# Optimization experiments

Measured on AMD Instinct MI355X. Metric: run time of the kernel, lower is better.

Reference implementation:

```python
"""Hybrid bidirectional encoder trunk: DEPTH layers, each = [adaLN-modulated RMSNorm -> parallel token mixers
(differential attention with ALiBi | bidirectional HGRN2 | bidirectional GLA) -> per-branch D_MODEL projections merged
by per-channel sigmoid gates -> output projection -> gated residual] then [adaLN-modulated RMSNorm -> squared-ReLU MLP
-> gated residual]; final RMSNorm.

Inputs:  x (BATCH, SEQ, D_MODEL) float32, c (BATCH, D_MODEL) float32 conditioning vector, plus stacked per-layer params.
Output:  (BATCH, SEQ, D_MODEL).
"""
import math
import jax, jax.numpy as jnp
from jax import lax
import numpy as np

D_MODEL = 1024
BATCH = 32
SEQ = 2048
DEPTH = 4

DA_HEADS = 4
DA_HEAD_DIM = 64
DA_V_DIM = 2 * DA_HEAD_DIM
DA_QK_WIDTH = DA_HEADS * 2 * DA_HEAD_DIM
DA_WIDTH = DA_HEADS * DA_V_DIM
Q_BLOCK = 128
HB_HEADS = 4
HB_HEAD_DIM = 64
HB_WIDTH = HB_HEADS * HB_HEAD_DIM
MAX_NEG_LOGIT = 80.0
GC_HEADS = 4
GC_KEY_DIM = 32
GC_VAL_DIM = 64
GC_KEY_WIDTH = GC_HEADS * GC_KEY_DIM
GC_WIDTH = GC_HEADS * GC_VAL_DIM
GC_GATE_RANK = 16
GC_GATE_NORMALIZER = 16.0
CHUNK = 64
N_BRANCH = 3
D_FF = 4 * D_MODEL
N_MOD = 6
EPS = 1e-6

IN_SIZES = (DA_QK_WIDTH, DA_QK_WIDTH, DA_WIDTH,
            HB_WIDTH, HB_WIDTH, HB_WIDTH, HB_WIDTH, HB_WIDTH,
            GC_KEY_WIDTH, GC_KEY_WIDTH, GC_WIDTH, GC_WIDTH,
            GC_GATE_RANK, GC_GATE_RANK,
            N_BRANCH * D_MODEL)
D_IN = (2 * DA_QK_WIDTH + DA_WIDTH + 5 * HB_WIDTH + 2 * GC_KEY_WIDTH + 2 * GC_WIDTH
        + 2 * GC_GATE_RANK + N_BRANCH * D_MODEL)


def rms_norm(x, g):
    xf = x.astype(jnp.float32)
    y = xf * lax.rsqrt(jnp.mean(xf * xf, axis=-1, keepdims=True) + EPS)
    return (y * g.astype(jnp.float32)).astype(x.dtype)


def split_cols(t, sizes):
    offs = np.cumsum(sizes)[:-1].tolist()
    return jnp.split(t, offs, axis=-1)


def to_heads(t, n_heads):
    b, s, w = t.shape
    return t.reshape(b, s, n_heads, w // n_heads).transpose(0, 2, 1, 3)


def from_heads(t):
    b, n, s, h = t.shape
    return t.transpose(0, 2, 1, 3).reshape(b, s, n * h)


def alibi_slopes(n):
    return jnp.array([2.0 ** (-8.0 * (i + 1) / n) for i in range(n)], dtype=jnp.float32)


def diff_attention(q, k, v, lam, slopes):
    """q, k: (B,H,2,S,d); v: (B,H,S,2d). Returns (softmax1 - lam*softmax2) @ v, (B,H,S,2d).
    Both maps carry the symmetric ALiBi penalty -m_h*|t-s|; queries are swept in Q_BLOCK blocks."""
    b, h, _, s, d = q.shape
    nb = s // Q_BLOCK
    scale = d ** -0.5
    q_blocks = jnp.moveaxis(q.reshape(b, h, 2, nb, Q_BLOCK, d), 3, 0)
    starts = jnp.arange(nb, dtype=jnp.int32) * Q_BLOCK
    key_pos = jnp.arange(s, dtype=jnp.int32)

    def one_block(args):
        qb, start = args
        scores = jnp.einsum('bhiqd,bhikd->bhiqk', qb, k).astype(jnp.float32) * scale
        q_pos = start + jnp.arange(Q_BLOCK, dtype=jnp.int32)
        dist = jnp.abs(q_pos[:, None] - key_pos[None, :]).astype(jnp.float32)
        scores = scores - slopes[:, None, None, None] * dist
        p = jax.nn.softmax(scores, axis=-1)
        w = p[:, :, 0] - lam * p[:, :, 1]
        return jnp.einsum('bhqk,bhkv->bhqv', w.astype(v.dtype), v)

    out = lax.map(one_block, (q_blocks, starts))
    return jnp.moveaxis(out, 0, 2).reshape(b, h, s, v.shape[-1])


def chunk_scan(q, k, v, log_a):
    """Gated linear recurrence S_t = diag(a_t) S_{t-1} + k_t v_t^T, o_t = S_t^T q_t, in chunkwise form.
    q, k, log_a: (B,H,S,dk); v: (B,H,S,dv). Returns (B,H,S,dv) float32."""
    b, h, s, dk = q.shape
    dv = v.shape[-1]
    nc = s // CHUNK

    def to_chunks(t):
        return jnp.moveaxis(t.astype(jnp.float32).reshape(b, h, nc, CHUNK, t.shape[-1]), 2, 0)

    causal_in_chunk = jnp.tril(jnp.ones((CHUNK, CHUNK), dtype=bool))[:, :, None]

    def step(state, inp):
        qc, kc, vc, ac = inp
        cum = jnp.cumsum(ac, axis=2)
        o_inter = jnp.einsum('bhtk,bhkv->bhtv', qc * jnp.exp(cum), state)
        diff = cum[:, :, :, None, :] - cum[:, :, None, :, :]
        decay = jnp.where(causal_in_chunk, jnp.exp(jnp.where(causal_in_chunk, diff, 0.0)), 0.0)
        scores = jnp.einsum('bhtk,bhsk,bhtsk->bhts', qc, kc, decay)
        o_intra = jnp.einsum('bhts,bhsv->bhtv', scores, vc)
        last = cum[:, :, -1:, :]
        new_state = jnp.exp(last[:, :, 0, :])[..., None] * state + jnp.einsum(
            'bhsk,bhsv->bhkv', kc * jnp.exp(last - cum), vc)
        return new_state, o_inter + o_intra

    state0 = jnp.zeros((b, h, dk, dv), jnp.float32)
    _, o = lax.scan(step, state0, (to_chunks(q), to_chunks(k), to_chunks(v), to_chunks(log_a)))
    return jnp.moveaxis(o, 0, 2).reshape(b, h, s, dv)


def bidir_scan(q, k_fwd, k_bwd, v, la_fwd, la_bwd):
    """Forward scan + backward scan (separate decays / keys per direction), summed."""
    flip = lambda t: jnp.flip(t, axis=2)
    fwd = chunk_scan(q, k_fwd, v, la_fwd)
    bwd = flip(chunk_scan(flip(q), flip(k_bwd), flip(v), flip(la_bwd)))
    return (fwd + bwd).astype(q.dtype)


def mixer_diff_attn(q_cols, k_cols, v_cols, lam_params, subln_g, layer_idx):
    b, s, _ = q_cols.shape

    def qk_heads(t):
        return t.reshape(b, s, DA_HEADS, 2, DA_HEAD_DIM).transpose(0, 2, 3, 1, 4)

    q = qk_heads(q_cols)
    k = qk_heads(k_cols)
    v = to_heads(v_cols, DA_HEADS)
    lam_init = 0.8 - 0.6 * math.exp(-0.3 * layer_idx)
    lp = lam_params.astype(jnp.float32)
    lam = jnp.exp(jnp.sum(lp[0] * lp[1])) - jnp.exp(jnp.sum(lp[2] * lp[3])) + lam_init
    o = diff_attention(q, k, v, lam, alibi_slopes(DA_HEADS))
    o = rms_norm(o, subln_g) * (1.0 - lam_init)
    return from_heads(o)


def mixer_hgrn2(q_cols, f_fwd_cols, f_bwd_cols, i_cols, g_cols, lower_bound, norm_g):
    """lower_bound: (2, HB_WIDTH) forget-gate lower bounds (fwd, bwd) for this layer."""
    q = jax.nn.silu(to_heads(q_cols, HB_HEADS)) * HB_HEAD_DIM ** -0.5
    v = to_heads(i_cols, HB_HEADS)

    def forget(cols, lb):
        z = to_heads(cols, HB_HEADS).astype(jnp.float32)
        lbh = lb.reshape(HB_HEADS, 1, HB_HEAD_DIM)
        log_f = jax.nn.log_sigmoid(z) + jnp.log1p(lbh * jnp.exp(jnp.minimum(-z, MAX_NEG_LOGIT)))
        k = (1.0 - lbh) * jax.nn.sigmoid(-z)
        return k, log_f

    k_f, la_f = forget(f_fwd_cols, lower_bound[0])
    k_b, la_b = forget(f_bwd_cols, lower_bound[1])
    o = rms_norm(bidir_scan(q, k_f, k_b, v, la_f, la_b), norm_g)
    return from_heads(o) * jax.nn.silu(g_cols)


def mixer_gla(q_cols, k_cols, v_cols, g_cols, lr_fwd, lr_bwd, gate_w2, gate_b, norm_g):
    q = to_heads(q_cols, GC_HEADS) * GC_KEY_DIM ** -0.5
    k = to_heads(k_cols, GC_HEADS)
    v = to_heads(v_cols, GC_HEADS)

    def log_decay(lr, w2, bias):
        z = (jnp.einsum('bsr,rk->bsk', lr, w2) + bias).astype(jnp.float32)
        return to_heads(jax.nn.log_sigmoid(z) / GC_GATE_NORMALIZER, GC_HEADS)

    la_f = log_decay(lr_fwd, gate_w2[0], gate_b[0])
    la_b = log_decay(lr_bwd, gate_w2[1], gate_b[1])
    o = rms_norm(bidir_scan(q, k, k, v, la_f, la_b), norm_g)
    return from_heads(o) * jax.nn.silu(g_cols)


def setup_inputs(seed: int = 0) -> dict:
    key = jax.random.key(seed)
    ks = jax.random.split(key, 21)
    nrm = lambda k, shape, scale: jax.random.normal(k, shape, jnp.float32) * scale
    gain = lambda k, shape: 1.0 + 0.05 * jax.random.normal(k, shape, jnp.float32)
    return {
        "x": nrm(ks[0], (BATCH, SEQ, D_MODEL), 1.0),
        "c": nrm(ks[1], (BATCH, D_MODEL), 1.0),
        "ada_w": nrm(ks[2], (DEPTH, D_MODEL, N_MOD * D_MODEL), 0.5 * D_MODEL ** -0.5),
        "ada_b": nrm(ks[3], (DEPTH, N_MOD * D_MODEL), 0.02),
        "norm_mix_g": gain(ks[4], (DEPTH, D_MODEL)),
        "norm_mlp_g": gain(ks[5], (DEPTH, D_MODEL)),
        "w_in": nrm(ks[6], (DEPTH, D_MODEL, D_IN), D_MODEL ** -0.5),
        "diff_lambda": nrm(ks[7], (DEPTH, 4, DA_HEAD_DIM), 0.1),
        "diff_subln_g": gain(ks[8], (DEPTH, DA_V_DIM)),
        "hgrn_lb_logits": nrm(ks[9], (DEPTH, 2, HB_WIDTH), 0.1),
        "hgrn_norm_g": gain(ks[10], (DEPTH, HB_HEAD_DIM)),
        "gla_gate_w2": nrm(ks[11], (DEPTH, 2, GC_GATE_RANK, GC_KEY_WIDTH), GC_GATE_RANK ** -0.5),
        "gla_gate_b": nrm(ks[12], (DEPTH, 2, GC_KEY_WIDTH), 0.1),
        "gla_norm_g": gain(ks[13], (DEPTH, GC_VAL_DIM)),
        "w_up_a": nrm(ks[14], (DEPTH, DA_WIDTH, D_MODEL), DA_WIDTH ** -0.5),
        "w_up_b": nrm(ks[15], (DEPTH, HB_WIDTH, D_MODEL), HB_WIDTH ** -0.5),
        "w_up_c": nrm(ks[16], (DEPTH, GC_WIDTH, D_MODEL), GC_WIDTH ** -0.5),
        "w_out": nrm(ks[17], (DEPTH, D_MODEL, D_MODEL), D_MODEL ** -0.5),
        "mlp_w1": nrm(ks[18], (DEPTH, D_MODEL, D_FF), D_MODEL ** -0.5),
        "mlp_w2": nrm(ks[19], (DEPTH, D_FF, D_MODEL), D_FF ** -0.5),
        "final_norm_g": gain(ks[20], (D_MODEL,)),
    }


def reference(x, c, ada_w, ada_b, norm_mix_g, norm_mlp_g, w_in, diff_lambda, diff_subln_g,
              hgrn_lb_logits, hgrn_norm_g, gla_gate_w2, gla_gate_b, gla_norm_g,
              w_up_a, w_up_b, w_up_c, w_out, mlp_w1, mlp_w2, final_norm_g):
    lb_w = jax.nn.softmax(hgrn_lb_logits.astype(jnp.float32), axis=0)
    lower_bounds = jnp.cumsum(lb_w, axis=0) - lb_w[0:1]
    cond = jax.nn.silu(c)
    for l in range(DEPTH):
        mod = cond @ ada_w[l] + ada_b[l]
        sh_m, sc_m, gt_m, sh_f, sc_f, gt_f = [t[:, None, :] for t in jnp.split(mod, N_MOD, axis=-1)]

        h = rms_norm(x, norm_mix_g[l]) * (1.0 + sc_m) + sh_m
        proj = jnp.einsum('bsd,de->bse', h, w_in[l])
        (a_q, a_k, a_v, b_q, b_ff, b_fb, b_i, b_g,
         c_q, c_k, c_v, c_g, c_lrf, c_lrb, gates) = split_cols(proj, IN_SIZES)
        o_a = mixer_diff_attn(a_q, a_k, a_v, diff_lambda[l], diff_subln_g[l], l)
        o_b = mixer_hgrn2(b_q, b_ff, b_fb, b_i, b_g, lower_bounds[l], hgrn_norm_g[l])
        o_c = mixer_gla(c_q, c_k, c_v, c_g, c_lrf, c_lrb, gla_gate_w2[l], gla_gate_b[l], gla_norm_g[l])
        g_a, g_b, g_c = jnp.split(jax.nn.sigmoid(gates), N_BRANCH, axis=-1)
        merged = g_a * (o_a @ w_up_a[l]) + g_b * (o_b @ w_up_b[l]) + g_c * (o_c @ w_up_c[l])
        x = x + gt_m * (merged @ w_out[l])

        h = rms_norm(x, norm_mlp_g[l]) * (1.0 + sc_f) + sh_f
        x = x + gt_f * (jnp.square(jax.nn.relu(h @ mlp_w1[l])) @ mlp_w2[l])
    return rms_norm(x, final_norm_g)
```

## Files before the change

### kernel.hip

```cpp
#include <hip/hip_runtime.h>
#include <hip/hip_cooperative_groups.h>
#include <cstdio>
#include <cstdint>
namespace cg = cooperative_groups;

#define LAS __attribute__((address_space(3)))
typedef unsigned short bf16_t;
typedef short bf16x8 __attribute__((ext_vector_type(8)));
typedef float f32x4 __attribute__((ext_vector_type(4)));
typedef float f32x2 __attribute__((ext_vector_type(2)));
typedef float f32x16 __attribute__((ext_vector_type(16)));
typedef unsigned u32x4 __attribute__((ext_vector_type(4)));
typedef short s16x4 __attribute__((ext_vector_type(4)));
typedef unsigned char uchar;

constexpr int D = 1024, SEQ = 2048, BATCH = 32, DEPTH = 4, DIN = 6688, LDP = 6912, DFF = 4096, NMOD = 6;
constexpr int GB = 16, TG = GB * SEQ, NGRP = BATCH / GB;
constexpr int CQ = 0, CK = 512, CV = 1024, BQ = 1536, BFF = 1792, BFB = 2048, BI = 2304, BG = 2560;
constexpr int GQ = 2816, GK = 2944, GV = 3072, GG = 3328, GLF = 3584, GLB = 3600, GATE = 3616;
constexpr float EPS = 1e-6f, LOG2E = 1.4426950408889634f;
constexpr float QSCALE = 0.125f * LOG2E;

constexpr size_t MiB = 1u << 20;
constexpr size_t WS_CTL = 0;
constexpr size_t WS_MOD = 1 * MiB;
constexpr size_t WS_WIN = 4 * MiB;
constexpr size_t WS_WUP = 58 * MiB;
constexpr size_t WS_WOUT = 66 * MiB;
constexpr size_t WS_W1 = 74 * MiB;
constexpr size_t WS_W2 = 106 * MiB;
constexpr size_t WS_HB = 138 * MiB;
constexpr size_t WS_OCAT = 202 * MiB;
constexpr size_t WS_OFWD = 266 * MiB;
constexpr size_t WS_PROJ = 330 * MiB;
constexpr size_t WS_U = WS_PROJ;
constexpr size_t WS_OBWD = 762 * MiB;
constexpr size_t WS_END = 826 * MiB;
constexpr int LDS_BYTES = 148 * 1024;

__device__ __forceinline__ unsigned f2bf(float f) { unsigned u = __builtin_bit_cast(unsigned, f); return (u + 0x7fffu + ((u >> 16) & 1u)) >> 16; }
__device__ __forceinline__ unsigned pk2(float lo, float hi) { return f2bf(lo) | (f2bf(hi) << 16); }
__device__ __forceinline__ float bf2f(bf16_t v) { return __builtin_bit_cast(float, (unsigned)v << 16); }
__device__ __forceinline__ float bflo(unsigned u) { return __builtin_bit_cast(float, u << 16); }
__device__ __forceinline__ float bfhi(unsigned u) { return __builtin_bit_cast(float, u & 0xffff0000u); }
typedef __bf16 bf16x2_t __attribute__((ext_vector_type(2)));
__device__ __forceinline__ unsigned cvt_pk_bf16(float lo, float hi) { f32x2 v = {lo, hi}; bf16x2_t b = __builtin_convertvector(v, bf16x2_t); return __builtin_bit_cast(unsigned, b); }
__device__ __forceinline__ float wave_sum(float v) {
#pragma unroll
    for (int o = 1; o < 64; o <<= 1) v += __shfl_xor(v, o);
    return v;
}
__device__ __forceinline__ int tid_fresh() { int t = threadIdx.x; asm volatile("" : "+v"(t)); return t; }
__device__ __forceinline__ float sigmoidf_(float z) { return 1.f / (1.f + __expf(-z)); }

namespace pg8 {
constexpr int BM = 256, BK = 64, HALF = 128, HTB = HALF * BK * 2, STAGE_BYTES = 8 * HTB, NXCD = 8, WGM = 8;
__host__ __device__ __forceinline__ int lds_byte(int r, int c) { const int st = (r >> 4) * 2 + (c >> 5), rr = r & 15, cc = c & 31, ob = rr * 64 + cc * 2; return st * 1024 + (ob ^ (((ob >> 9) & 1) << 5)); }
__host__ __device__ __forceinline__ void stage_rc(int b, int& R, int& C) { const int st = b / 1024, sb = b % 1024, swz = sb ^ (((sb >> 9) & 1) << 5); R = (st >> 1) * 16 + swz / 64; C = (st & 1) * 32 + (swz % 64) / 2; }
__host__ __device__ __forceinline__ int perm32(int rho) { const int n = rho >> 4, i = rho & 15; return 8 * (i >> 2) + 4 * n + (i & 3); }

struct Unit { int pm, pn, koff, nt, seg; };
struct Gemm { const bf16_t* A; const bf16_t* Bt; int K; };

struct Order {
    int nM, nN, nwg, G, c, nseg, ntfull;
    __device__ void init(int M, int N, int K, int G_, int c_, int nseg_) { nM = M / BM; nN = N / BM; nwg = nM * nN; G = G_; c = c_; nseg = nseg_; ntfull = K / BK; }
    __device__ bool next(int i, Unit& u) const {
        int ti = i, seg = 0;
        if (nseg == 3) { ti = i / 3; seg = i - ti * 3; }
        const long L = (long)ti * G + c; if (L >= nwg) return false;
        int wgid = (int)L; { const int q = nwg / NXCD, r = nwg % NXCD, xcd = wgid % NXCD, off = wgid / NXCD; wgid = (xcd < r ? xcd * (q + 1) : r * (q + 1) + (xcd - r) * q) + off; }
        const int nig = WGM * nN, gid = wgid / nig, fm = gid * WGM, gsz = (nM - fm) < WGM ? (nM - fm) : WGM;
        u.pm = fm + ((wgid % nig) % gsz); u.pn = (wgid % nig) / gsz; u.seg = seg;
        if (nseg == 3) { u.koff = seg == 0 ? 0 : (seg == 1 ? 512 : 768); u.nt = seg == 0 ? 8 : 4; } else { u.koff = 0; u.nt = ntfull; }
        return true;
    }
};

struct EpiProj {
    bf16_t* O;
    __device__ __forceinline__ bool zero_after(const Unit&) const { return true; }
    __device__ __forceinline__ void operator()(f32x4 (&acc)[2][2][4][2], const Unit& u, int wr, int wc, int fr, int fq) const {
        const int row0 = u.pm * BM + wr * 64 + fr, col0 = u.pn * BM + wc * 32 + 8 * fq;
        const float sc = (u.pn < 2) ? QSCALE : 1.f;
#pragma unroll
        for (int ai = 0; ai < 2; ++ai)
#pragma unroll
            for (int m = 0; m < 4; ++m) { bf16_t* rowp = O + (size_t)(row0 + ai * HALF + m * 16) * LDP + col0;
#pragma unroll
                for (int bj = 0; bj < 2; ++bj) { f32x4 v0 = acc[ai][bj][m][0] * sc, v1 = acc[ai][bj][m][1] * sc;
                    u32x4 w; w.x = cvt_pk_bf16(v0[0], v0[1]); w.y = cvt_pk_bf16(v0[2], v0[3]); w.z = cvt_pk_bf16(v1[0], v1[1]); w.w = cvt_pk_bf16(v1[2], v1[3]);
                    *(u32x4*)(rowp + bj * HALF) = w; } }
    }
};
struct EpiRelu2 {
    bf16_t* O;
    __device__ __forceinline__ bool zero_after(const Unit&) const { return true; }
    __device__ __forceinline__ void operator()(f32x4 (&acc)[2][2][4][2], const Unit& u, int wr, int wc, int fr, int fq) const {
        const int row0 = u.pm * BM + wr * 64 + fr, col0 = u.pn * BM + wc * 32 + 8 * fq;
#pragma unroll
        for (int ai = 0; ai < 2; ++ai)
#pragma unroll
            for (int m = 0; m < 4; ++m) { bf16_t* rowp = O + (size_t)(row0 + ai * HALF + m * 16) * DFF + col0;
#pragma unroll
                for (int bj = 0; bj < 2; ++bj) { f32x4 v0 = acc[ai][bj][m][0], v1 = acc[ai][bj][m][1];
#pragma unroll
                    for (int j = 0; j < 4; ++j) { float a = fmaxf(v0[j], 0.f), b = fmaxf(v1[j], 0.f); v0[j] = a * a; v1[j] = b * b; }
                    u32x4 w; w.x = cvt_pk_bf16(v0[0], v0[1]); w.y = cvt_pk_bf16(v0[2], v0[3]); w.z = cvt_pk_bf16(v1[0], v1[1]); w.w = cvt_pk_bf16(v1[2], v1[3]);
                    *(u32x4*)(rowp + bj * HALF) = w; } }
    }
};
struct EpiRes {
    const float* base; float* out; const float* gate;
    __device__ __forceinline__ bool zero_after(const Unit&) const { return true; }
    __device__ __forceinline__ void operator()(f32x4 (&acc)[2][2][4][2], const Unit& u, int wr, int wc, int fr, int fq) const {
// ... 139 lines not shown
#undef PG8_MMA
#undef PG8_WAIT_V
#undef PG8_WAIT_L
#undef PG8_BAR
#undef PG8_SCHED
}
}

__device__ __forceinline__ int crow(int r, int hi) { return (r & 3) + 8 * (r >> 2) + 4 * hi; }
__device__ __forceinline__ s16x4 vtr(const LAS uchar* p) { return __builtin_bit_cast(s16x4, __builtin_amdgcn_ds_read_tr16_b64_v4i16((LAS s16x4*)p)); }
__device__ __forceinline__ float xhalf_max(float m) { auto rr = __builtin_amdgcn_permlane32_swap(__builtin_bit_cast(unsigned, m), __builtin_bit_cast(unsigned, m), false, false); return fmaxf(__builtin_bit_cast(float, rr[0]), __builtin_bit_cast(float, rr[1])); }
__device__ __forceinline__ float xhalf_sum(float m) { auto rr = __builtin_amdgcn_permlane32_swap(__builtin_bit_cast(unsigned, m), __builtin_bit_cast(unsigned, m), false, false); return __builtin_bit_cast(float, rr[0]) + __builtin_bit_cast(float, rr[1]); }

__device__ __forceinline__ void glds16(const void* gsrc, unsigned lds_dst) { unsigned keep;
    asm volatile("s_mov_b32 %0, m0\n\ts_mov_b32 m0, %2\n\ts_nop 0\n\tglobal_load_lds_dwordx4 %1, off\n\ts_mov_b32 m0, %0" : "=&s"(keep) : "v"(gsrc), "s"(lds_dst) : "memory"); }
constexpr int ATT_SLOT = 32768, ATT_WSF = 98304;
__device__ __forceinline__ void attn_unit(LAS uchar* lds, const bf16_t* proj, bf16_t* ocat, int bl, int h, int qb, float lam, float laminit, const float* sg) {
    const int tid = tid_fresh(), lane = tid & 63, r32 = lane & 31, hi = lane >> 5;
    const int wave = __builtin_amdgcn_readfirstlane(tid >> 6), mi = wave >> 2, rb = wave & 3;
    const size_t rowbase = (size_t)bl * SEQ;
    const int q0 = qb * 128 + rb * 32;
    const float m2 = exp2f(-2.f * (float)(h + 1)) * LOG2E;
    bf16x8 qf[4];
    { const bf16_t* qp = proj + (rowbase + q0 + r32) * LDP + CQ + h * 128 + mi * 64 + hi * 8;
#pragma unroll
      for (int d0 = 0; d0 < 4; ++d0) qf[d0] = *(const bf16x8*)(qp + d0 * 16); }
    const bf16_t* ksrc0 = proj + (rowbase + lane) * LDP + CK + h * 128 + wave * 8;
    const bf16_t* ksrc1 = ksrc0 + 64;
    const bf16_t* vsrc0 = proj + (rowbase + 16 * (wave & 3) + (lane >> 2)) * LDP + CV + h * 128 + (wave >> 2) * 32 + (lane & 3) * 8;
    const bf16_t* vsrc1 = vsrc0 + 64;
    const unsigned lds0 = (unsigned)(uintptr_t)lds + (unsigned)wave * 1024u;
#define ATT_ISSUE(t, sb) do { const size_t go_ = (size_t)(t) * 64 * LDP; const unsigned d_ = (unsigned)__builtin_amdgcn_readfirstlane((int)(lds0 + (unsigned)(sb))); \
        glds16(ksrc0 + go_, d_); glds16(ksrc1 + go_, d_ + 8192u); glds16(vsrc0 + go_, d_ + 16384u); glds16(vsrc1 + go_, d_ + 24576u); } while (0)
    LAS float* wsf = (LAS float*)(lds + ATT_WSF) + wave * 64;
    f32x16 o[4];
#pragma unroll
    for (int d = 0; d < 4; ++d)
#pragma unroll
        for (int r = 0; r < 16; ++r) o[d][r] = 0.f;
    float mhat = 0.f;
    f32x16 ol;
#pragma unroll
    for (int r = 0; r < 16; ++r) ol[r] = 0.f;
    const bf16x8 ones = (bf16x8){0x3F80, 0x3F80, 0x3F80, 0x3F80, 0x3F80, 0x3F80, 0x3F80, 0x3F80};
    const int kfo = (mi * 8 + hi) * 1024 + r32 * 16;
    const int vfo = 16384 + ((lane >> 4) & 1) * 32 + (lane & 3) * 8 + (4 * hi + ((lane & 15) >> 2)) * 64;
    ATT_ISSUE(0, 0); ATT_ISSUE(1, ATT_SLOT);
    int slot_c = 0, slot_n = 2 * ATT_SLOT;
    for (int t = 0; t < SEQ / 64; ++t) {
        if (t + 1 < SEQ / 64) asm volatile("s_waitcnt vmcnt(4) lgkmcnt(0)" ::: "memory"); else asm volatile("s_waitcnt vmcnt(0) lgkmcnt(0)" ::: "memory");
        __builtin_amdgcn_s_barrier();
        asm volatile("" ::: "memory");
        if (t + 2 < SEQ / 64) ATT_ISSUE(t + 2, slot_n);
        const LAS uchar* sl = lds + slot_c;
        { const int nx = slot_c + ATT_SLOT; slot_n = slot_c; slot_c = (nx == 3 * ATT_SLOT) ? 0 : nx; }
        const float dq = (float)(q0 + r32 - 64 * t - 4 * hi);
        f32x16 p0, p1;
#pragma unroll
        for (int r = 0; r < 16; ++r) { const float kc = (float)((r & 3) + 8 * (r >> 2));
            p0[r] = __builtin_fmaf(-m2, __builtin_fabsf(dq - kc), -mhat); p1[r] = __builtin_fmaf(-m2, __builtin_fabsf(dq - kc - 32.f), -mhat); }
#pragma unroll
        for (int d0 = 0; d0 < 4; ++d0) {
            const bf16x8 a0 = *(const LAS bf16x8*)(sl + kfo + d0 * 2048), a1 = *(const LAS bf16x8*)(sl + kfo + d0 * 2048 + 512);
            p0 = __builtin_amdgcn_mfma_f32_32x32x16_bf16(a0, qf[d0], p0, 0, 0, 0);
            p1 = __builtin_amdgcn_mfma_f32_32x32x16_bf16(a1, qf[d0], p1, 0, 0, 0); }
        float rm = fmaxf(p0[0], p1[0]);
#pragma unroll
        for (int r = 1; r < 16; ++r) rm = fmaxf(rm, fmaxf(p0[r], p1[r]));
        rm = xhalf_max(rm);
        const bool first = (t == 0);
        if (first || __any(rm > 8.f)) {
            const float dl = first ? rm : fmaxf(rm, 0.f);
            mhat += dl;
#pragma unroll
            for (int r = 0; r < 16; ++r) { p0[r] -= dl; p1[r] -= dl; }
            if (!first) {
                const float f = __builtin_amdgcn_exp2f(-dl);
                if (hi == 0) wsf[r32] = f;
                float fr_[16];
#pragma unroll
                for (int r = 0; r < 16; ++r) fr_[r] = wsf[crow(r, hi)];
#pragma unroll
                for (int d = 0; d < 4; ++d)
#pragma unroll
                    for (int r = 0; r < 16; ++r) o[d][r] *= fr_[r];
#pragma unroll
// ... 57 lines not shown
__device__ __forceinline__ void scan_item(LAS uchar* lds, const bf16_t* proj, float* oraw0, float* oraw1, bf16_t* ocat, unsigned* done, int bl, int h, int dir, const float* lb  ,
                                          const float* normg  , const float* w2  , const float* gbias  ) {
    constexpr int KPW = DK / 8, TB = 32, NS = TB / 16, NR = TB / 8, GS = 4;
    LAS float* sA = (LAS float*)lds;
    LAS float* sK = sA + TB * DK;
    LAS float* sQ = sK + TB * DK;
    LAS float* sV = sQ + TB * DK;
    LAS float* sP = sV + TB * 64;
    const int tid = tid_fresh(), lane = tid & 63, wave = __builtin_amdgcn_readfirstlane(tid >> 6);
    const int ps = tid >> 5, pi = tid & 31;
    const size_t rowbase = (size_t)bl * SEQ;
    float* oraw = dir == 0 ? oraw0 : oraw1;
    __syncthreads();
    {
        float lb0 = 0.f, lb1 = 0.f, w2c[16], bias = 0.f;
        if (HG) { lb0 = lb[dir * 256 + h * 64 + pi]; lb1 = lb[dir * 256 + h * 64 + pi + 32]; }
        else {
#pragma unroll
            for (int r = 0; r < 16; ++r) w2c[r] = w2[(dir * 16 + r) * 128 + h * 32 + pi];
            bias = gbias[dir * 128 + h * 32 + pi]; }
        f32x2 S[KPW / 2];
#pragma unroll
        for (int j = 0; j < KPW / 2; ++j) S[j] = (f32x2){0.f, 0.f};
        bf16_t rz0[NS], rz1[NS], rq0[NS], rq1[NS], rv0[NS], rv1[NS], rk0[NS]; u32x4 rl0[NS], rl1[NS];
#pragma unroll
        for (int i = 0; i < NS; ++i) { rz0[i] = rz1[i] = rq0[i] = rq1[i] = rv0[i] = rv1[i] = rk0[i] = 0; rl0[i] = rl1[i] = (u32x4){0, 0, 0, 0}; }
#define SCAN_LOAD(blk) do { _Pragma("unroll") for (int i_ = 0; i_ < NS; ++i_) { const int st_ = (blk) * TB + ps + 16 * i_; const int tok_ = dir == 0 ? st_ : 2047 - st_; const bf16_t* pr_ = proj + (rowbase + tok_) * LDP; \
        if (HG) { const int zc_ = (dir == 0 ? BFF : BFB) + h * 64 + pi; rz0[i_] = pr_[zc_]; rz1[i_] = pr_[zc_ + 32]; rq0[i_] = pr_[BQ + h * 64 + pi]; rq1[i_] = pr_[BQ + h * 64 + pi + 32]; rv0[i_] = pr_[BI + h * 64 + pi]; rv1[i_] = pr_[BI + h * 64 + pi + 32]; } \
        else { const u32x4* lp_ = (const u32x4*)(pr_ + (dir == 0 ? GLF : GLB)); rl0[i_] = lp_[0]; rl1[i_] = lp_[1]; rk0[i_] = pr_[GK + h * 32 + pi]; rq0[i_] = pr_[GQ + h * 32 + pi]; rv0[i_] = pr_[GV + h * 64 + pi]; rv1[i_] = pr_[GV + h * 64 + pi + 32]; } } } while (0)
        SCAN_LOAD(0);
        for (int blk = 0; blk < SEQ / TB; ++blk) {
#pragma unroll
            for (int i = 0; i < NS; ++i) {
                const int st = ps + 16 * i;
                if (HG) {
                    const float z0 = bf2f(rz0[i]), z1 = bf2f(rz1[i]);
                    const float s0 = __builtin_amdgcn_rcpf(1.f + __expf(-z0)), s1 = __builtin_amdgcn_rcpf(1.f + __expf(-z1));
                    sA[st * 64 + pi] = s0 * (1.f + lb0 * __expf(fminf(-z0, 80.f))); sA[st * 64 + pi + 32] = s1 * (1.f + lb1 * __expf(fminf(-z1, 80.f)));
                    sK[st * 64 + pi] = (1.f - lb0) * __builtin_amdgcn_rcpf(1.f + __expf(z0)); sK[st * 64 + pi + 32] = (1.f - lb1) * __builtin_amdgcn_rcpf(1.f + __expf(z1));
                    const float q0 = bf2f(rq0[i]), q1 = bf2f(rq1[i]);
                    sQ[st * 64 + pi] = q0 * __builtin_amdgcn_rcpf(1.f + __expf(-q0)) * 0.125f; sQ[st * 64 + pi + 32] = q1 * __builtin_amdgcn_rcpf(1.f + __expf(-q1)) * 0.125f;
                } else {
                    float z = bias;
#pragma unroll
                    for (int j = 0; j < 4; ++j) { z += bflo(rl0[i][j]) * w2c[2 * j] + bfhi(rl0[i][j]) * w2c[2 * j + 1]; z += bflo(rl1[i][j]) * w2c[8 + 2 * j] + bfhi(rl1[i][j]) * w2c[8 + 2 * j + 1]; }
                    const float ls = fminf(z, 0.f) - __logf(1.f + __expf(-fabsf(z)));
                    sA[st * 32 + pi] = __expf(ls * (1.f / 16.f));
                    sK[st * 32 + pi] = bf2f(rk0[i]);
                    sQ[st * 32 + pi] = bf2f(rq0[i]) * 0.17677669529663687f;
                }
                sV[st * 64 + pi] = bf2f(rv0[i]); sV[st * 64 + pi + 32] = bf2f(rv1[i]);
            }
            __syncthreads();
            if (blk + 1 < SEQ / TB) SCAN_LOAD(blk + 1);
            for (int s0_ = 0; s0_ < TB; s0_ += GS) {
                float vv[GS]; f32x4 a4[GS][KPW / 4], k4[GS][KPW / 4], q4[GS][KPW / 4];
#pragma unroll
                for (int g = 0; g < GS; ++g) { const int s = s0_ + g; vv[g] = sV[s * 64 + lane];
#pragma unroll
                    for (int j4 = 0; j4 < KPW / 4; ++j4) { a4[g][j4] = *(const LAS f32x4*)(sA + s * DK + wave * KPW + j4 * 4); k4[g][j4] = *(const LAS f32x4*)(sK + s * DK + wave * KPW + j4 * 4); q4[g][j4] = *(const LAS f32x4*)(sQ + s * DK + wave * KPW + j4 * 4); } }
                float po[GS];
#pragma unroll
                for (int g = 0; g < GS; ++g) {
                    f32x2 op = (f32x2){0.f, 0.f};
#pragma unroll
                    for (int j4 = 0; j4 < KPW / 4; ++j4) {
                        const f32x2 kv0 = (f32x2){k4[g][j4][0], k4[g][j4][1]} * vv[g], kv1 = (f32x2){k4[g][j4][2], k4[g][j4][3]} * vv[g];
                        S[2 * j4] = __builtin_elementwise_fma((f32x2){a4[g][j4][0], a4[g][j4][1]}, S[2 * j4], kv0);
                        S[2 * j4 + 1] = __builtin_elementwise_fma((f32x2){a4[g][j4][2], a4[g][j4][3]}, S[2 * j4 + 1], kv1);
                        op = __builtin_elementwise_fma((f32x2){q4[g][j4][0], q4[g][j4][1]}, S[2 * j4], op);
                        op = __builtin_elementwise_fma((f32x2){q4[g][j4][2], q4[g][j4][3]}, S[2 * j4 + 1], op); }
                    po[g] = op[0] + op[1]; }
#pragma unroll
                for (int g = 0; g < GS; ++g) sP[((s0_ + g) * 8 + wave) * 64 + lane] = po[g];
            }
            __syncthreads();
#pragma unroll
            for (int j2 = 0; j2 < NR; ++j2) {
                const int s = wave + 8 * j2; const int tok = dir == 0 ? blk * TB + s : 2047 - (blk * TB + s);
                float sum = 0.f;
#pragma unroll
                for (int w = 0; w < 8; ++w) sum += sP[(s * 8 + w) * 64 + lane];
                oraw[(rowbase + tok) * 512 + (HG ? 0 : 256) + h * 64 + lane] = sum;
            }
        }
#undef SCAN_LOAD
    }
    asm volatile("s_waitcnt vmcnt(0)" ::: "memory");
    __syncthreads();
    LAS unsigned* flg = (LAS unsigned*)(lds + 147456 - 128);
    if (tid == 0) { __builtin_amdgcn_fence(__ATOMIC_RELEASE, "agent"); asm volatile("s_waitcnt vmcnt(0)" ::: "memory");
        const unsigned old = __hip_atomic_fetch_add(done, 1u, __ATOMIC_RELAXED, __HIP_MEMORY_SCOPE_AGENT);
        __builtin_amdgcn_fence(__ATOMIC_ACQUIRE, "agent"); asm volatile("s_waitcnt vmcnt(0)" ::: "memory");
        flg[0] = old; }
    __syncthreads();
    if (flg[0] == 1u) {
        if (lane == 0 && tid != 0) { __builtin_amdgcn_fence(__ATOMIC_ACQUIRE, "agent"); asm volatile("s_waitcnt vmcnt(0)" ::: "memory"); }
        __syncthreads();
        const float ng = normg[lane];
        for (int t = wave; t < SEQ; t += 8) {
            const size_t o = (rowbase + t) * 512 + (HG ? 0 : 256) + h * 64 + lane;
            const float tot = __hip_atomic_load(oraw0 + o, __ATOMIC_RELAXED, __HIP_MEMORY_SCOPE_AGENT) + __hip_atomic_load(oraw1 + o, __ATOMIC_RELAXED, __HIP_MEMORY_SCOPE_AGENT);
            const float ssq = wave_sum(tot * tot);
            const float gvv = bf2f(proj[(rowbase + t) * LDP + (HG ? BG : GG) + h * 64 + lane]);
            const float outv = tot * rsqrtf(ssq * (1.f / 64.f) + EPS) * ng * (gvv * __builtin_amdgcn_rcpf(1.f + __expf(-gvv)));
            ocat[(rowbase + t) * D + (HG ? 512 : 768) + h * 64 + lane] = (bf16_t)f2bf(outv);
        }
    }
    __syncthreads();
}

__device__ __forceinline__ void norm_rows_mod(const float* src, bf16_t* dst, const float* g, const float* modl  , int grow0, int shoff, int scoff) {
    const int tid = tid_fresh(), lane = tid & 63, gw = blockIdx.x * 8 + __builtin_amdgcn_readfirstlane(tid >> 6), NGW = gridDim.x * 8;
    for (int m = gw; m < TG; m += NGW) {
        const int b = (grow0 + m) >> 11;
        const f32x4* xr = (const f32x4*)(src + (size_t)m * D) + lane;
        const f32x4* gr = (const f32x4*)g + lane; const f32x4* sh = (const f32x4*)(modl + (size_t)b * (NMOD * D) + shoff) + lane; const f32x4* sc = (const f32x4*)(modl + (size_t)b * (NMOD * D) + scoff) + lane;
        f32x4 v[4]; float s = 0.f;
#pragma unroll
        for (int j = 0; j < 4; ++j) { v[j] = xr[64 * j]; s += (v[j].x * v[j].x + v[j].y * v[j].y) + (v[j].z * v[j].z + v[j].w * v[j].w); }
        const float r = rsqrtf(wave_sum(s) * (1.f / D) + EPS);
        unsigned long long* o8 = (unsigned long long*)(dst + (size_t)m * D) + lane;
#pragma unroll
        for (int j = 0; j < 4; ++j) { const f32x4 y = v[j] * r * gr[64 * j] * (1.f + sc[64 * j]) + sh[64 * j];
            o8[64 * j] = (unsigned long long)pk2(y.x, y.y) | ((unsigned long long)pk2(y.z, y.w) << 32); }
    }
}
__device__ __forceinline__ void norm_rows_final(float* x, const float* g) {
    const int tid = tid_fresh(), lane = tid & 63, gw = blockIdx.x * 8 + __builtin_amdgcn_readfirstlane(tid >> 6), NGW = gridDim.x * 8;
// ... 195 lines not shown
            if (r < I_UB) { transpose_item(KF(P_WUB) + (size_t)l * 256 * D, D, wup_t + (size_t)l * D * D, D, 0, 512, scr, r / 32, r % 32, lane); continue; } r -= I_UB;
            if (r < I_UC) { transpose_item(KF(P_WUC) + (size_t)l * 256 * D, D, wup_t + (size_t)l * D * D, D, 0, 768, scr, r / 32, r % 32, lane); continue; } r -= I_UC;
            if (r < I_O) { transpose_item(KF(P_WOUT) + (size_t)l * D * D, D, wout_t + (size_t)l * D * D, D, 0, 0, scr, r / 32, r % 32, lane); continue; } r -= I_O;
            if (r < I_1) { transpose_item(KF(P_W1) + (size_t)l * D * DFF, DFF, w1_t + (size_t)l * DFF * D, D, 0, 0, scr, r / 128, r % 128, lane); continue; } r -= I_1;
            transpose_item(KF(P_W2) + (size_t)l * DFF * D, D, w2_t + (size_t)l * D * DFF, DFF, 0, 0, scr, r / 32, r % 32, lane);
        }
        for (int i = blockIdx.x * 512 + tid; i < 4 * 28672; i += gridDim.x * 512) { const int l = i / 28672, r = i % 28672;
            *(u32x4*)(win_t + (size_t)l * LDP * D + (size_t)DIN * D + (size_t)r * 8) = (u32x4){0u, 0u, 0u, 0u}; }
    }
#endif
    }
    GRID_SYNC();
    if (threadIdx.x < 2) ((LAS unsigned*)(lds + 147456 - 256))[threadIdx.x] = 0u;
    (void)xcd_barrier_post((unsigned*)(KWS() + WS_CTL) + CW_XBAR, (volatile LAS unsigned*)(lds + 147456 - 256));

    for (int grp = 0; grp < NGRP; ++grp) {
        for (int l = 0; l < DEPTH; ++l) {
            {
                uchar* ws = KWS(); const float* pv = (const float*)(ws + WS_CTL) + 8192;
                const float* src = (l == 0 ? KF(P_X) : (const float*)karg(P_OUT)) + (size_t)grp * TG * D;
                norm_rows_mod(src, (bf16_t*)(ws + WS_HB), pv + l * D, (const float*)(ws + WS_MOD) + (size_t)l * 32 * (NMOD * D), grp * TG, 0, D);
            }
            XSYNC();
            { uchar* ws = KWS(); pg8::Gemm g{(const bf16_t*)(ws + WS_HB), (const bf16_t*)(ws + WS_WIN) + (size_t)l * LDP * D, D}; pg8::Order S; S.init(TG, LDP, D, gridDim.x, blockIdx.x, 1); pg8::EpiProj E{(bf16_t*)(ws + WS_PROJ)};
#ifndef NO_EPIPROJ
              pg8::gemm_phase<pg8::EpiProj>(lds, g, S, E);
#endif
            }
            XSYNC();
            {
                uchar* ws = KWS(); const float* ctlf = (const float*)(ws + WS_CTL); const float* pv = ctlf + 8192;
                const int xq = blockIdx.x & 7; unsigned* ctr = (unsigned*)(ws + WS_CTL) + ((grp * DEPTH + l) * 8 + xq) * 4;
                const float lam = ctlf[1024 + l], laminit = ctlf[1028 + l];
                const bf16_t* PROJ = (const bf16_t*)(ws + WS_PROJ); bf16_t* OCAT = (bf16_t*)(ws + WS_OCAT); float* OFWD = (float*)(ws + WS_OFWD);
                LAS int* itm = (LAS int*)(lds + 147456 - 64);
                const int tid = tid_fresh();
                for (;;) {
                    __syncthreads();
                    if (tid == 0) itm[0] = (int)atomicAdd(ctr, 1u);
                    __syncthreads();
                    const int it = itm[0];
                    constexpr int NPQ = GB * 4 / 8;
                    if (it >= 4 * NPQ + NPQ * 16) break;
                    float* OBWD = (float*)(ws + WS_OBWD);
                    if (it < 2 * NPQ) { const int p = (it >> 1) * 8 + xq; unsigned* dn = (unsigned*)(ws + WS_CTL) + 40960 + (((grp * DEPTH + l) * GB * 4 + p) * 2);
                        scan_item<64, true>(lds, PROJ, OFWD, OBWD, OCAT, dn, p >> 2, p & 3, it & 1, ctlf + 2048 + l * 512, pv + 8704 + l * 64, nullptr, nullptr);
                    } else if (it < 4 * NPQ) { const int i2 = it - 2 * NPQ; const int p = (i2 >> 1) * 8 + xq; unsigned* dn = (unsigned*)(ws + WS_CTL) + 40960 + (((grp * DEPTH + l) * GB * 4 + p) * 2 + 1);
                        scan_item<32, false>(lds, PROJ, OFWD, OBWD, OCAT, dn, p >> 2, p & 3, i2 & 1, nullptr, pv + 26368 + l * 64, pv + 8960 + l * 4096, pv + 25344 + l * 256);
                    } else { const int u = it - 4 * NPQ, p = (u >> 4) * 8 + xq;
                        attn_unit(lds, PROJ, OCAT, p >> 2, p & 3, u & 15, lam, laminit, pv + 8192 + l * 128);
                    }
                }
            }
            XSYNC();
            { uchar* ws = KWS(); pg8::Gemm g{(const bf16_t*)(ws + WS_OCAT), (const bf16_t*)(ws + WS_WUP) + (size_t)l * D * D, D}; pg8::Order S; S.init(TG, D, D, gridDim.x, blockIdx.x, 3); pg8::EpiMerge E{(const bf16_t*)(ws + WS_PROJ), (bf16_t*)(ws + WS_HB)};
#ifndef NO_EPIMERGE
              pg8::gemm_phase<pg8::EpiMerge>(lds, g, S, E);
#endif
            }
            XSYNC();
            { uchar* ws = KWS(); pg8::Gemm g{(const bf16_t*)(ws + WS_HB), (const bf16_t*)(ws + WS_WOUT) + (size_t)l * D * D, D}; pg8::Order S; S.init(TG, D, D, gridDim.x, blockIdx.x, 1);
              float* xg = (float*)karg(P_OUT) + (size_t)grp * TG * D;
              pg8::EpiRes E{l == 0 ? KF(P_X) + (size_t)grp * TG * D : xg, xg, (const float*)(ws + WS_MOD) + ((size_t)l * 32 + grp * GB) * (NMOD * D) + 2 * D};
#ifndef NO_EPIRES
              pg8::gemm_phase<pg8::EpiRes>(lds, g, S, E);
#endif
            }
            XSYNC();
            {
                uchar* ws = KWS(); const float* pv = (const float*)(ws + WS_CTL) + 8192;
                norm_rows_mod((const float*)karg(P_OUT) + (size_t)grp * TG * D, (bf16_t*)(ws + WS_HB), pv + 4096 + l * D, (const float*)(ws + WS_MOD) + (size_t)l * 32 * (NMOD * D), grp * TG, 3 * D, 4 * D);
            }
            XSYNC();
// ... 39 lines not shown
```

Baseline: 16.81 ms.

## Write attention Q/K/V to head-major buffer, double-buffer scan loads, batch norm-gate loads

```diff
diff --git a/kernel.hip b/kernel.hip
--- a/kernel.hip
+++ b/kernel.hip
@@ -35,7 +35,8 @@
 constexpr size_t WS_PROJ = 330 * MiB;
 constexpr size_t WS_U = WS_PROJ;
 constexpr size_t WS_OBWD = 762 * MiB;
-constexpr size_t WS_END = 826 * MiB;
+constexpr size_t WS_ATT = 826 * MiB;
+constexpr size_t WS_END = 922 * MiB;
 constexpr int LDS_BYTES = 148 * 1024;
 
 __device__ __forceinline__ unsigned f2bf(float f) { unsigned u = __builtin_bit_cast(unsigned, f); return (u + 0x7fffu + ((u >> 16) & 1u)) >> 16; }
@@ -78,19 +79,22 @@
 };
 
 struct EpiProj {
-    bf16_t* O;
+    bf16_t* O; bf16_t* att;
     __device__ __forceinline__ bool zero_after(const Unit&) const { return true; }
     __device__ __forceinline__ void operator()(f32x4 (&acc)[2][2][4][2], const Unit& u, int wr, int wc, int fr, int fq) const {
         const int row0 = u.pm * BM + wr * 64 + fr, col0 = u.pn * BM + wc * 32 + 8 * fq;
         const float sc = (u.pn < 2) ? QSCALE : 1.f;
+        const bool toatt = u.pn < 6;
 #pragma unroll
         for (int ai = 0; ai < 2; ++ai)
 #pragma unroll
-            for (int m = 0; m < 4; ++m) { bf16_t* rowp = O + (size_t)(row0 + ai * HALF + m * 16) * LDP + col0;
+            for (int m = 0; m < 4; ++m) { const int row = row0 + ai * HALF + m * 16; bf16_t* rowp = O + (size_t)row * LDP + col0;
 #pragma unroll
                 for (int bj = 0; bj < 2; ++bj) { f32x4 v0 = acc[ai][bj][m][0] * sc, v1 = acc[ai][bj][m][1] * sc;
                     u32x4 w; w.x = cvt_pk_bf16(v0[0], v0[1]); w.y = cvt_pk_bf16(v0[2], v0[3]); w.z = cvt_pk_bf16(v1[0], v1[1]); w.w = cvt_pk_bf16(v1[2], v1[3]);
-                    *(u32x4*)(rowp + bj * HALF) = w; } }
+                    if (toatt) { const int seg = u.pn * 2 + bj, typ = seg >> 2, hh = seg & 3;
+                        *(u32x4*)(att + ((size_t)(((row >> 11) * 4 + hh) * SEQ + (row & 2047))) * 384 + typ * 128 + wc * 32 + 8 * fq) = w; }
+                    else *(u32x4*)(rowp + bj * HALF) = w; } }
     }
 };
 struct EpiRelu2 {
@@ -276,15 +280,18 @@
     const int q0 = qb * 128 + rb * 32;
     const float m2 = exp2f(-2.f * (float)(h + 1)) * LOG2E;
     bf16x8 qf[4];
-    { const bf16_t* qp = proj + (rowbase + q0 + r32) * LDP + CQ + h * 128 + mi * 64 + hi * 8;
+    const bf16_t* att = proj;
+    const size_t hb = (size_t)(bl * 4 + h) * SEQ;
+    { const bf16_t* qp = att + (hb + q0 + r32) * 384 + mi * 64 + hi * 8;
 #pragma unroll
       for (int d0 = 0; d0 < 4; ++d0) qf[d0] = *(const bf16x8*)(qp + d0 * 16); }
-    const bf16_t* ksrc0 = proj + (rowbase + lane) * LDP + CK + h * 128 + wave * 8;
-    const bf16_t* ksrc1 = ksrc0 + 64;
-    const bf16_t* vsrc0 = proj + (rowbase + 16 * (wave & 3) + (lane >> 2)) * LDP + CV + h * 128 + (wave >> 2) * 32 + (lane & 3) * 8;
+    const int kkey = 4 * wave + (lane >> 4);
+    const bf16_t* ksrc0 = att + (hb + kkey) * 384 + 128 + (((lane & 15) ^ (kkey & 15)) * 8);
+    const bf16_t* ksrc1 = ksrc0 + (size_t)32 * 384;
+    const bf16_t* vsrc0 = att + (hb + 16 * (wave & 3) + (lane >> 2)) * 384 + 256 + (wave >> 2) * 32 + (lane & 3) * 8;
     const bf16_t* vsrc1 = vsrc0 + 64;
     const unsigned lds0 = (unsigned)(uintptr_t)lds + (unsigned)wave * 1024u;
-#define ATT_ISSUE(t, sb) do { const size_t go_ = (size_t)(t) * 64 * LDP; const unsigned d_ = (unsigned)__builtin_amdgcn_readfirstlane((int)(lds0 + (unsigned)(sb))); \
+#define ATT_ISSUE(t, sb) do { const size_t go_ = (size_t)(t) * 64 * 384; const unsigned d_ = (unsigned)__builtin_amdgcn_readfirstlane((int)(lds0 + (unsigned)(sb))); \
         glds16(ksrc0 + go_, d_); glds16(ksrc1 + go_, d_ + 8192u); glds16(vsrc0 + go_, d_ + 16384u); glds16(vsrc1 + go_, d_ + 24576u); } while (0)
     LAS float* wsf = (LAS float*)(lds + ATT_WSF) + wave * 64;
     f32x16 o[4];
@@ -297,7 +304,9 @@
 #pragma unroll
     for (int r = 0; r < 16; ++r) ol[r] = 0.f;
     const bf16x8 ones = (bf16x8){0x3F80, 0x3F80, 0x3F80, 0x3F80, 0x3F80, 0x3F80, 0x3F80, 0x3F80};
-    const int kfo = (mi * 8 + hi) * 1024 + r32 * 16;
+    int kfo[4];
+#pragma unroll
+    for (int d0 = 0; d0 < 4; ++d0) kfo[d0] = r32 * 256 + (((mi * 8 + 2 * d0 + hi) ^ (r32 & 15)) * 16);
     const int vfo = 16384 + ((lane >> 4) & 1) * 32 + (lane & 3) * 8 + (4 * hi + ((lane & 15) >> 2)) * 64;
     ATT_ISSUE(0, 0); ATT_ISSUE(1, ATT_SLOT);
     int slot_c = 0, slot_n = 2 * ATT_SLOT;
@@ -315,7 +324,7 @@
             p0[r] = __builtin_fmaf(-m2, __builtin_fabsf(dq - kc), -mhat); p1[r] = __builtin_fmaf(-m2, __builtin_fabsf(dq - kc - 32.f), -mhat); }
 #pragma unroll
         for (int d0 = 0; d0 < 4; ++d0) {
-            const bf16x8 a0 = *(const LAS bf16x8*)(sl + kfo + d0 * 2048), a1 = *(const LAS bf16x8*)(sl + kfo + d0 * 2048 + 512);
+            const bf16x8 a0 = *(const LAS bf16x8*)(sl + kfo[d0]), a1 = *(const LAS bf16x8*)(sl + kfo[d0] + 8192);
             p0 = __builtin_amdgcn_mfma_f32_32x32x16_bf16(a0, qf[d0], p0, 0, 0, 0);
             p1 = __builtin_amdgcn_mfma_f32_32x32x16_bf16(a1, qf[d0], p1, 0, 0, 0); }
         float rm = fmaxf(p0[0], p1[0]);
@@ -419,37 +428,38 @@
         f32x2 S[KPW / 2];
 #pragma unroll
         for (int j = 0; j < KPW / 2; ++j) S[j] = (f32x2){0.f, 0.f};
-        bf16_t rz0[NS], rz1[NS], rq0[NS], rq1[NS], rv0[NS], rv1[NS], rk0[NS]; u32x4 rl0[NS], rl1[NS];
-#pragma unroll
-        for (int i = 0; i < NS; ++i) { rz0[i] = rz1[i] = rq0[i] = rq1[i] = rv0[i] = rv1[i] = rk0[i] = 0; rl0[i] = rl1[i] = (u32x4){0, 0, 0, 0}; }
-#define SCAN_LOAD(blk) do { _Pragma("unroll") for (int i_ = 0; i_ < NS; ++i_) { const int st_ = (blk) * TB + ps + 16 * i_; const int tok_ = dir == 0 ? st_ : 2047 - st_; const bf16_t* pr_ = proj + (rowbase + tok_) * LDP; \
-        if (HG) { const int zc_ = (dir == 0 ? BFF : BFB) + h * 64 + pi; rz0[i_] = pr_[zc_]; rz1[i_] = pr_[zc_ + 32]; rq0[i_] = pr_[BQ + h * 64 + pi]; rq1[i_] = pr_[BQ + h * 64 + pi + 32]; rv0[i_] = pr_[BI + h * 64 + pi]; rv1[i_] = pr_[BI + h * 64 + pi + 32]; } \
-        else { const u32x4* lp_ = (const u32x4*)(pr_ + (dir == 0 ? GLF : GLB)); rl0[i_] = lp_[0]; rl1[i_] = lp_[1]; rk0[i_] = pr_[GK + h * 32 + pi]; rq0[i_] = pr_[GQ + h * 32 + pi]; rv0[i_] = pr_[GV + h * 64 + pi]; rv1[i_] = pr_[GV + h * 64 + pi + 32]; } } } while (0)
-        SCAN_LOAD(0);
-        for (int blk = 0; blk < SEQ / TB; ++blk) {
+        bf16_t rz0[2][NS], rz1[2][NS], rq0[2][NS], rq1[2][NS], rv0[2][NS], rv1[2][NS], rk0[2][NS]; u32x4 rl0[2][NS], rl1[2][NS];
+#pragma unroll
+        for (int i = 0; i < NS; ++i) for (int e = 0; e < 2; ++e) { rz0[e][i] = rz1[e][i] = rq0[e][i] = rq1[e][i] = rv0[e][i] = rv1[e][i] = rk0[e][i] = 0; rl0[e][i] = rl1[e][i] = (u32x4){0, 0, 0, 0}; }
+#define SCAN_LOAD(blk, E_) do { _Pragma("unroll") for (int i_ = 0; i_ < NS; ++i_) { const int st_ = (blk) * TB + ps + 16 * i_; const int tok_ = dir == 0 ? st_ : 2047 - st_; const bf16_t* pr_ = proj + (rowbase + tok_) * LDP; \
+        if (HG) { const int zc_ = (dir == 0 ? BFF : BFB) + h * 64 + pi; rz0[E_][i_] = pr_[zc_]; rz1[E_][i_] = pr_[zc_ + 32]; rq0[E_][i_] = pr_[BQ + h * 64 + pi]; rq1[E_][i_] = pr_[BQ + h * 64 + pi + 32]; rv0[E_][i_] = pr_[BI + h * 64 + pi]; rv1[E_][i_] = pr_[BI + h * 64 + pi + 32]; } \
+        else { const u32x4* lp_ = (const u32x4*)(pr_ + (dir == 0 ? GLF : GLB)); rl0[E_][i_] = lp_[0]; rl1[E_][i_] = lp_[1]; rk0[E_][i_] = pr_[GK + h * 32 + pi]; rq0[E_][i_] = pr_[GQ + h * 32 + pi]; rv0[E_][i_] = pr_[GV + h * 64 + pi]; rv1[E_][i_] = pr_[GV + h * 64 + pi + 32]; } } } while (0)
+        SCAN_LOAD(0, 0); SCAN_LOAD(1, 1);
+        for (int blk2 = 0; blk2 < SEQ / TB; blk2 += 2) {
+            { const int blk = blk2;
 #pragma unroll
             for (int i = 0; i < NS; ++i) {
                 const int st = ps + 16 * i;
                 if (HG) {
-                    const float z0 = bf2f(rz0[i]), z1 = bf2f(rz1[i]);
+                    const float z0 = bf2f(rz0[0][i]), z1 = bf2f(rz1[0][i]);
                     const float s0 = __builtin_amdgcn_rcpf(1.f + __expf(-z0)), s1 = __builtin_amdgcn_rcpf(1.f + __expf(-z1));
                     sA[st * 64 + pi] = s0 * (1.f + lb0 * __expf(fminf(-z0, 80.f))); sA[st * 64 + pi + 32] = s1 * (1.f + lb1 * __expf(fminf(-z1, 80.f)));
                     sK[st * 64 + pi] = (1.f - lb0) * __builtin_amdgcn_rcpf(1.f + __expf(z0)); sK[st * 64 + pi + 32] = (1.f - lb1) * __builtin_amdgcn_rcpf(1.f + __expf(z1));
-                    const float q0 = bf2f(rq0[i]), q1 = bf2f(rq1[i]);
+                    const float q0 = bf2f(rq0[0][i]), q1 = bf2f(rq1[0][i]);
                     sQ[st * 64 + pi] = q0 * __builtin_amdgcn_rcpf(1.f + __expf(-q0)) * 0.125f; sQ[st * 64 + pi + 32] = q1 * __builtin_amdgcn_rcpf(1.f + __expf(-q1)) * 0.125f;
                 } else {
                     float z = bias;
 #pragma unroll
-                    for (int j = 0; j < 4; ++j) { z += bflo(rl0[i][j]) * w2c[2 * j] + bfhi(rl0[i][j]) * w2c[2 * j + 1]; z += bflo(rl1[i][j]) * w2c[8 + 2 * j] + bfhi(rl1[i][j]) * w2c[8 + 2 * j + 1]; }
+                    for (int j = 0; j < 4; ++j) { z += bflo(rl0[0][i][j]) * w2c[2 * j] + bfhi(rl0[0][i][j]) * w2c[2 * j + 1]; z += bflo(rl1[0][i][j]) * w2c[8 + 2 * j] + bfhi(rl1[0][i][j]) * w2c[8 + 2 * j + 1]; }
                     const float ls = fminf(z, 0.f) - __logf(1.f + __expf(-fabsf(z)));
                     sA[st * 32 + pi] = __expf(ls * (1.f / 16.f));
-                    sK[st * 32 + pi] = bf2f(rk0[i]);
-                    sQ[st * 32 + pi] = bf2f(rq0[i]) * 0.17677669529663687f;
+                    sK[st * 32 + pi] = bf2f(rk0[0][i]);
+                    sQ[st * 32 + pi] = bf2f(rq0[0][i]) * 0.17677669529663687f;
                 }
-                sV[st * 64 + pi] = bf2f(rv0[i]); sV[st * 64 + pi + 32] = bf2f(rv1[i]);
-            }
-            __syncthreads();
-            if (blk + 1 < SEQ / TB) SCAN_LOAD(blk + 1);
+                sV[st * 64 + pi] = bf2f(rv0[0][i]); sV[st * 64 + pi + 32] = bf2f(rv1[0][i]);
+            }
+            asm volatile("s_waitcnt lgkmcnt(0)" ::: "memory"); __builtin_amdgcn_s_barrier(); asm volatile("" ::: "memory");
+            if (blk + 2 < SEQ / TB) SCAN_LOAD(blk + 2, 0);
             for (int s0_ = 0; s0_ < TB; s0_ += GS) {
                 float vv[GS]; f32x4 a4[GS][KPW / 4], k4[GS][KPW / 4], q4[GS][KPW / 4];
 #pragma unroll
@@ -471,7 +481,7 @@
 #pragma unroll
                 for (int g = 0; g < GS; ++g) sP[((s0_ + g) * 8 + wave) * 64 + lane] = po[g];
             }
-            __syncthreads();
+            asm volatile("s_waitcnt lgkmcnt(0)" ::: "memory"); __builtin_amdgcn_s_barrier(); asm volatile("" ::: "memory");
 #pragma unroll
             for (int j2 = 0; j2 < NR; ++j2) {
                 const int s = wave + 8 * j2; const int tok = dir == 0 ? blk * TB + s : 2047 - (blk * TB + s);
@@ -479,6 +489,62 @@
 #pragma unroll
                 for (int w = 0; w < 8; ++w) sum += sP[(s * 8 + w) * 64 + lane];
                 oraw[(rowbase + tok) * 512 + (HG ? 0 : 256) + h * 64 + lane] = sum;
+            }
+            }
+            { const int blk = blk2 + 1;
+#pragma unroll
+            for (int i = 0; i < NS; ++i) {
+                const int st = ps + 16 * i;
+                if (HG) {
+                    const float z0 = bf2f(rz0[1][i]), z1 = bf2f(rz1[1][i]);
+                    const float s0 = __builtin_amdgcn_rcpf(1.f + __expf(-z0)), s1 = __builtin_amdgcn_rcpf(1.f + __expf(-z1));
+                    sA[st * 64 + pi] = s0 * (1.f + lb0 * __expf(fminf(-z0, 80.f))); sA[st * 64 + pi + 32] = s1 * (1.f + lb1 * __expf(fminf(-z1, 80.f)));
+                    sK[st * 64 + pi] = (1.f - lb0) * __builtin_amdgcn_rcpf(1.f + __expf(z0)); sK[st * 64 + pi + 32] = (1.f - lb1) * __builtin_amdgcn_rcpf(1.f + __expf(z1));
+                    const float q0 = bf2f(rq0[1][i]), q1 = bf2f(rq1[1][i]);
+                    sQ[st * 64 + pi] = q0 * __builtin_amdgcn_rcpf(1.f + __expf(-q0)) * 0.125f; sQ[st * 64 + pi + 32] = q1 * __builtin_amdgcn_rcpf(1.f + __expf(-q1)) * 0.125f;
+                } else {
+                    float z = bias;
+#pragma unroll
+                    for (int j = 0; j < 4; ++j) { z += bflo(rl0[1][i][j]) * w2c[2 * j] + bfhi(rl0[1][i][j]) * w2c[2 * j + 1]; z += bflo(rl1[1][i][j]) * w2c[8 + 2 * j] + bfhi(rl1[1][i][j]) * w2c[8 + 2 * j + 1]; }
+                    const float ls = fminf(z, 0.f) - __logf(1.f + __expf(-fabsf(z)));
+                    sA[st * 32 + pi] = __expf(ls * (1.f / 16.f));
+                    sK[st * 32 + pi] = bf2f(rk0[1][i]);
+                    sQ[st * 32 + pi] = bf2f(rq0[1][i]) * 0.17677669529663687f;
+                }
+                sV[st * 64 + pi] = bf2f(rv0[1][i]); sV[st * 64 + pi + 32] = bf2f(rv1[1][i]);
+            }
+            asm volatile("s_waitcnt lgkmcnt(0)" ::: "memory"); __builtin_amdgcn_s_barrier(); asm volatile("" ::: "memory");
+            if (blk + 2 < SEQ / TB) SCAN_LOAD(blk + 2, 1);
+            for (int s0_ = 0; s0_ < TB; s0_ += GS) {
+                float vv[GS]; f32x4 a4[GS][KPW / 4], k4[GS][KPW / 4], q4[GS][KPW / 4];
+#pragma unroll
+                for (int g = 0; g < GS; ++g) { const int s = s0_ + g; vv[g] = sV[s * 64 + lane];
+#pragma unroll
+                    for (int j4 = 0; j4 < KPW / 4; ++j4) { a4[g][j4] = *(const LAS f32x4*)(sA + s * DK + wave * KPW + j4 * 4); k4[g][j4] = *(const LAS f32x4*)(sK + s * DK + wave * KPW + j4 * 4); q4[g][j4] = *(const LAS f32x4*)(sQ + s * DK + wave * KPW + j4 * 4); } }
+                float po[GS];
+#pragma unroll
+                for (int g = 0; g < GS; ++g) {
+                    f32x2 op = (f32x2){0.f, 0.f};
+#pragma unroll
+                    for (int j4 = 0; j4 < KPW / 4; ++j4) {
+                        const f32x2 kv0 = (f32x2){k4[g][j4][0], k4[g][j4][1]} * vv[g], kv1 = (f32x2){k4[g][j4][2], k4[g][j4][3]} * vv[g];
+                        S[2 * j4] = __builtin_elementwise_fma((f32x2){a4[g][j4][0], a4[g][j4][1]}, S[2 * j4], kv0);
+                        S[2 * j4 + 1] = __builtin_elementwise_fma((f32x2){a4[g][j4][2], a4[g][j4][3]}, S[2 * j4 + 1], kv1);
+                        op = __builtin_elementwise_fma((f32x2){q4[g][j4][0], q4[g][j4][1]}, S[2 * j4], op);
+                        op = __builtin_elementwise_fma((f32x2){q4[g][j4][2], q4[g][j4][3]}, S[2 * j4 + 1], op); }
+                    po[g] = op[0] + op[1]; }
+#pragma unroll
+                for (int g = 0; g < GS; ++g) sP[((s0_ + g) * 8 + wave) * 64 + lane] = po[g];
+            }
+            asm volatile("s_waitcnt lgkmcnt(0)" ::: "memory"); __builtin_amdgcn_s_barrier(); asm volatile("" ::: "memory");
+#pragma unroll
+            for (int j2 = 0; j2 < NR; ++j2) {
+                const int s = wave + 8 * j2; const int tok = dir == 0 ? blk * TB + s : 2047 - (blk * TB + s);
+                float sum = 0.f;
+#pragma unroll
+                for (int w = 0; w < 8; ++w) sum += sP[(s * 8 + w) * 64 + lane];
+                oraw[(rowbase + tok) * 512 + (HG ? 0 : 256) + h * 64 + lane] = sum;
+            }
             }
         }
 #undef SCAN_LOAD
@@ -495,13 +561,20 @@
         if (lane == 0 && tid != 0) { __builtin_amdgcn_fence(__ATOMIC_ACQUIRE, "agent"); asm volatile("s_waitcnt vmcnt(0)" ::: "memory"); }
         __syncthreads();
         const float ng = normg[lane];
-        for (int t = wave; t < SEQ; t += 8) {
-            const size_t o = (rowbase + t) * 512 + (HG ? 0 : 256) + h * 64 + lane;
-            const float tot = __hip_atomic_load(oraw0 + o, __ATOMIC_RELAXED, __HIP_MEMORY_SCOPE_AGENT) + __hip_atomic_load(oraw1 + o, __ATOMIC_RELAXED, __HIP_MEMORY_SCOPE_AGENT);
-            const float ssq = wave_sum(tot * tot);
-            const float gvv = bf2f(proj[(rowbase + t) * LDP + (HG ? BG : GG) + h * 64 + lane]);
-            const float outv = tot * rsqrtf(ssq * (1.f / 64.f) + EPS) * ng * (gvv * __builtin_amdgcn_rcpf(1.f + __expf(-gvv)));
-            ocat[(rowbase + t) * D + (HG ? 512 : 768) + h * 64 + lane] = (bf16_t)f2bf(outv);
+        for (int t0 = wave * 16; t0 < SEQ; t0 += 128) {
+            float fa[16], fb[16]; bf16_t gq[16];
+#pragma unroll
+            for (int i = 0; i < 16; ++i) { const size_t o = (rowbase + t0 + i) * 512 + (HG ? 0 : 256) + h * 64 + lane;
+                fa[i] = __hip_atomic_load(oraw0 + o, __ATOMIC_RELAXED, __HIP_MEMORY_SCOPE_AGENT); fb[i] = __hip_atomic_load(oraw1 + o, __ATOMIC_RELAXED, __HIP_MEMORY_SCOPE_AGENT);
+                gq[i] = proj[(rowbase + t0 + i) * LDP + (HG ? BG : GG) + h * 64 + lane]; }
+#pragma unroll
+            for (int i = 0; i < 16; ++i) {
+                const float tot = fa[i] + fb[i];
+                const float ssq = wave_sum(tot * tot);
+                const float gvv = bf2f(gq[i]);
+                const float outv = tot * rsqrtf(ssq * (1.f / 64.f) + EPS) * ng * (gvv * __builtin_amdgcn_rcpf(1.f + __expf(-gvv)));
+                ocat[(rowbase + t0 + i) * D + (HG ? 512 : 768) + h * 64 + lane] = (bf16_t)f2bf(outv);
+            }
         }
     }
     __syncthreads();
@@ -743,7 +816,7 @@
                 norm_rows_mod(src, (bf16_t*)(ws + WS_HB), pv + l * D, (const float*)(ws + WS_MOD) + (size_t)l * 32 * (NMOD * D), grp * TG, 0, D);
             }
             XSYNC();
-            { uchar* ws = KWS(); pg8::Gemm g{(const bf16_t*)(ws + WS_HB), (const bf16_t*)(ws + WS_WIN) + (size_t)l * LDP * D, D}; pg8::Order S; S.init(TG, LDP, D, gridDim.x, blockIdx.x, 1); pg8::EpiProj E{(bf16_t*)(ws + WS_PROJ)};
+            { uchar* ws = KWS(); pg8::Gemm g{(const bf16_t*)(ws + WS_HB), (const bf16_t*)(ws + WS_WIN) + (size_t)l * LDP * D, D}; pg8::Order S; S.init(TG, LDP, D, gridDim.x, blockIdx.x, 1); pg8::EpiProj E{(bf16_t*)(ws + WS_PROJ), (bf16_t*)(ws + WS_ATT)};
 #ifndef NO_EPIPROJ
               pg8::gemm_phase<pg8::EpiProj>(lds, g, S, E);
 #endif
@@ -769,7 +842,7 @@
                     } else if (it < 4 * NPQ) { const int i2 = it - 2 * NPQ; const int p = (i2 >> 1) * 8 + xq; unsigned* dn = (unsigned*)(ws + WS_CTL) + 40960 + (((grp * DEPTH + l) * GB * 4 + p) * 2 + 1);
                         scan_item<32, false>(lds, PROJ, OFWD, OBWD, OCAT, dn, p >> 2, p & 3, i2 & 1, nullptr, pv + 26368 + l * 64, pv + 8960 + l * 4096, pv + 25344 + l * 256);
                     } else { const int u = it - 4 * NPQ, p = (u >> 4) * 8 + xq;
-                        attn_unit(lds, PROJ, OCAT, p >> 2, p & 3, u & 15, lam, laminit, pv + 8192 + l * 128);
+                        attn_unit(lds, (const bf16_t*)(ws + WS_ATT), OCAT, p >> 2, p & 3, u & 15, lam, laminit, pv + 8192 + l * 128);
                     }
                 }
             }
```

Measured after the change: 16.04 ms. 1.05x faster.
